# Performance work log

Measured on AMD Instinct MI355X. Metric: run time of the kernel, lower is better.

Reference implementation:

```python
import math
import jax, jax.numpy as jnp
from jax import lax

D_MODEL = 1024
BATCH = 2
SEQ = 16384
DEPTH = 4

N_MIXERS = 4
EPS = 1e-6
CONV_WIDTH = 1024
CONV_K = 3
FOX_HEADS = 8
FOX_HEAD_DIM = 128
FOX_WIDTH = FOX_HEADS * FOX_HEAD_DIM
Q_BLOCK = 128
GDN_HEADS = 8
GDN_HEAD_DIM = 128
GDN_WIDTH = GDN_HEADS * GDN_HEAD_DIM
GDN_CONV_K = 4
GDN_CHUNK = 64
SWA_HEADS = 16
SWA_KV_HEADS = 4
SWA_GROUP = SWA_HEADS // SWA_KV_HEADS
SWA_HEAD_DIM = 64
SWA_WIDTH = SWA_HEADS * SWA_HEAD_DIM
SWA_KV_WIDTH = SWA_KV_HEADS * SWA_HEAD_DIM
WINDOW = 128
ROPE_THETA = 10000.0

N_CONV_LAYERS = (DEPTH + 3) // 4
N_FOX_LAYERS = (DEPTH + 2) // 4
N_GDN_LAYERS = (DEPTH + 1) // 4
N_SWA_LAYERS = DEPTH // 4


def rms_norm(x, w):
    x32 = x.astype(jnp.float32)
    y = x32 * lax.rsqrt(jnp.mean(x32 * x32, axis=-1, keepdims=True) + EPS)
    return (y * w.astype(jnp.float32)).astype(x.dtype)


def causal_conv(u, w):
    K = w.shape[0]
    S = u.shape[1]
    up = jnp.pad(u, ((0, 0), (K - 1, 0), (0, 0)))
    out = up[:, 0:S] * w[0]
    for k in range(1, K):
        out = out + up[:, k:k + S] * w[k]
    return out


def rope(x, positions):
    d = x.shape[-1]
    half = d // 2
    inv_freq = ROPE_THETA ** (-jnp.arange(half, dtype=jnp.float32) / half)
    ang = positions.astype(jnp.float32)[..., None] * inv_freq
    cos = jnp.cos(ang)[:, :, None, :]
    sin = jnp.sin(ang)[:, :, None, :]
    x32 = x.astype(jnp.float32)
    x1, x2 = x32[..., :half], x32[..., half:]
    return jnp.concatenate([x1 * cos - x2 * sin, x2 * cos + x1 * sin], axis=-1).astype(x.dtype)


def conv_mixer(h, w_in, w_conv, w_out):
    proj = h @ w_in
    b_gate, c_gate, v, z = jnp.split(proj, 4, axis=-1)
    y = b_gate * causal_conv(c_gate * v, w_conv)
    return (y * jax.nn.silu(z)) @ w_out


def fox_mixer(h, w_in, b_f, w_out):
    B_, S, _ = h.shape
    H, d = FOX_HEADS, FOX_HEAD_DIM
    proj = h @ w_in
    q, k, v, z, f_logit = jnp.split(proj, [FOX_WIDTH, 2 * FOX_WIDTH, 3 * FOX_WIDTH, 4 * FOX_WIDTH], axis=-1)
    q = q.reshape(B_, S, H, d)
    k = k.reshape(B_, S, H, d)
    v = v.reshape(B_, S, H, d)
    log_f = jax.nn.log_sigmoid((f_logit + b_f).astype(jnp.float32))
    c = jnp.cumsum(log_f, axis=1)
    c_keys = c.transpose(0, 2, 1)
    nblk = S // Q_BLOCK
    q_blocks = q.reshape(B_, nblk, Q_BLOCK, H, d).transpose(1, 0, 2, 3, 4)
    c_blocks = c.reshape(B_, nblk, Q_BLOCK, H).transpose(1, 0, 3, 2)
    scale = 1.0 / math.sqrt(d)
    k_pos = jnp.arange(S)

    def block(args):
        i, q_i, c_i = args
        s = jnp.einsum('bqhd,bkhd->bhqk', q_i, k).astype(jnp.float32) * scale
        decay = c_i[..., :, None] - c_keys[:, :, None, :]
        q_pos = i * Q_BLOCK + jnp.arange(Q_BLOCK)
        mask = k_pos[None, :] <= q_pos[:, None]
        logits = jnp.where(mask, s + decay, -jnp.inf)
        p = jax.nn.softmax(logits, axis=-1)
        return jnp.einsum('bhqk,bkhd->bqhd', p.astype(v.dtype), v)

    o = lax.map(block, (jnp.arange(nblk), q_blocks, c_blocks))
    o = o.transpose(1, 0, 2, 3, 4).reshape(B_, S, FOX_WIDTH)
    return (o * jax.nn.silu(z)) @ w_out


def chunk_gated_delta(q, k, v, g, beta):
    B_, S, H, dk = q.shape
    dv = v.shape[-1]
    C = GDN_CHUNK
    n = S // C
    f32 = jnp.float32

    def chunks(t):
        return t.astype(f32).reshape(B_, n, C, H, -1).transpose(0, 3, 1, 2, 4)

    q, k, v = chunks(q), chunks(k), chunks(v)
    beta = beta.astype(f32).reshape(B_, n, C, H).transpose(0, 3, 1, 2)
    g_cum = jnp.cumsum(g.astype(f32).reshape(B_, n, C, H).transpose(0, 3, 1, 2), axis=-1)
    k_beta = k * beta[..., None]
    v_beta = v * beta[..., None]
    idx = jnp.arange(C)
    causal = idx[:, None] >= idx[None, :]
    strict = idx[:, None] > idx[None, :]
    diff = g_cum[..., :, None] - g_cum[..., None, :]
    decay = jnp.where(causal, jnp.exp(jnp.where(causal, diff, 0.0)), 0.0)
    L = jnp.where(strict, jnp.einsum('bhnid,bhnjd->bhnij', k_beta, k) * decay, 0.0)
    eye = jnp.eye(C, dtype=f32)
    T = lax.linalg.triangular_solve(eye + L, jnp.broadcast_to(eye, L.shape), left_side=True, lower=True, unit_diagonal=True)
    u = T @ v_beta
    w = T @ (k_beta * jnp.exp(g_cum)[..., None])
    qk = jnp.where(causal, jnp.einsum('bhnid,bhnjd->bhnij', q, k) * decay, 0.0)
    g_last = g_cum[..., -1]
    k_dec = k * jnp.exp(g_last[..., None] - g_cum)[..., None]
    q_dec = q * jnp.exp(g_cum)[..., None]

    def to_scan(t):
        return jnp.moveaxis(t, 2, 0)

    def step(state, xs):
        qd, kd, u_c, w_c, qk_c, gl = xs
        v_new = u_c - w_c @ state
        o = qd @ state + qk_c @ v_new
        state = state * jnp.exp(gl)[..., None, None] + jnp.einsum('bhck,bhcv->bhkv', kd, v_new)
        return state, o

    state0 = jnp.zeros((B_, H, dk, dv), f32)
    xs = (to_scan(q_dec), to_scan(k_dec), to_scan(u), to_scan(w), to_scan(qk), to_scan(g_last))
    _, o = lax.scan(step, state0, xs)
    return o.transpose(1, 0, 3, 2, 4).reshape(B_, S, H, dv)


def gdn_mixer(h, w_in, w_conv, a_log, dt_bias, w_onorm, w_out):
    B_, S, _ = h.shape
    H, d = GDN_HEADS, GDN_HEAD_DIM
    proj = h @ w_in
    qkv, z, beta_logit, a_logit = jnp.split(proj, [3 * GDN_WIDTH, 4 * GDN_WIDTH, 4 * GDN_WIDTH + H], axis=-1)
    qkv = jax.nn.silu(causal_conv(qkv, w_conv))
    q, k, v = jnp.split(qkv, 3, axis=-1)
    q = q.reshape(B_, S, H, d).astype(jnp.float32)
    k = k.reshape(B_, S, H, d).astype(jnp.float32)
    v = v.reshape(B_, S, H, d)
    q = q * lax.rsqrt(jnp.sum(q * q, axis=-1, keepdims=True) + EPS) * (1.0 / math.sqrt(d))
    k = k * lax.rsqrt(jnp.sum(k * k, axis=-1, keepdims=True) + EPS)
    beta = jax.nn.sigmoid(beta_logit.astype(jnp.float32))
    g = -jnp.exp(a_log.astype(jnp.float32)) * jax.nn.softplus(a_logit.astype(jnp.float32) + dt_bias.astype(jnp.float32))
    o = chunk_gated_delta(q, k, v, g, beta)
    o = o * lax.rsqrt(jnp.mean(o * o, axis=-1, keepdims=True) + EPS) * w_onorm.astype(jnp.float32)
    o = o.reshape(B_, S, GDN_WIDTH).astype(h.dtype)
    return (o * jax.nn.silu(z)) @ w_out


def swa_mixer(h, positions, w_in, sinks, w_out):
    B_, S, _ = h.shape
    Hk, G, d = SWA_KV_HEADS, SWA_GROUP, SWA_HEAD_DIM
    proj = h @ w_in
    q, k, v, z = jnp.split(proj, [SWA_WIDTH, SWA_WIDTH + SWA_KV_WIDTH, SWA_WIDTH + 2 * SWA_KV_WIDTH], axis=-1)
    q = rope(q.reshape(B_, S, SWA_HEADS, d), positions)
    k = rope(k.reshape(B_, S, Hk, d), positions)
    v = v.reshape(B_, S, Hk, d)
    W = WINDOW
    nblk = S // W
    qb = q.reshape(B_, nblk, W, Hk, G, d)

    def band(t):
        tb = t.reshape(B_, nblk, W, Hk, d)
        prev = jnp.pad(tb, ((0, 0), (1, 0), (0, 0), (0, 0), (0, 0)))[:, :-1]
        return jnp.concatenate([prev, tb], axis=2)

    kk, vv = band(k), band(v)
    s = jnp.einsum('bnqhgd,bnkhd->bnhgqk', qb, kk).astype(jnp.float32) * (1.0 / math.sqrt(d))
    q_idx = jnp.arange(W)[:, None] + W
    k_idx = jnp.arange(2 * W)[None, :]
    rel = q_idx - k_idx
    blk = jnp.arange(nblk)[:, None, None]
    mask = (rel >= 0) & (rel < WINDOW) & (blk * W + k_idx - W >= 0)
    logits = jnp.where(mask[None, :, None, None, :, :], s, -jnp.inf)
    sink = sinks.astype(jnp.float32).reshape(1, 1, Hk, G, 1, 1)
    m = jnp.maximum(jnp.max(logits, axis=-1, keepdims=True), sink)
    e = jnp.exp(logits - m)
    p = e / (jnp.sum(e, axis=-1, keepdims=True) + jnp.exp(sink - m))
    o = jnp.einsum('bnhgqk,bnkhd->bnqhgd', p.astype(vv.dtype), vv).reshape(B_, S, SWA_WIDTH)
    return (o * jax.nn.silu(z)) @ w_out


def setup_inputs(seed: int = 0) -> dict:
    key = jax.random.key(seed)
    ks = jax.random.split(key, 24)
    f32 = jnp.float32
    D = D_MODEL

    def lin(k, shape):
        return jax.random.normal(k, shape, f32) * (shape[-2] ** -0.5)

    x = jax.random.normal(ks[0], (BATCH, SEQ, D), f32)
    offset = jax.random.randint(ks[1], (BATCH, 1), 0, 1024, dtype=jnp.int32)
    positions = offset + jnp.arange(SEQ, dtype=jnp.int32)[None, :]
    norm_w = 1.0 + 0.1 * jax.random.normal(ks[2], (DEPTH, D), f32)
    final_norm_w = 1.0 + 0.1 * jax.random.normal(ks[3], (D,), f32)
    conv_w_in = lin(ks[4], (N_CONV_LAYERS, D, 4 * CONV_WIDTH))
    conv_w_conv = jax.random.normal(ks[5], (N_CONV_LAYERS, CONV_K, CONV_WIDTH), f32) * (CONV_K ** -0.5)
    conv_w_out = lin(ks[6], (N_CONV_LAYERS, CONV_WIDTH, D))
    fox_w_in = lin(ks[7], (N_FOX_LAYERS, D, 4 * FOX_WIDTH + FOX_HEADS))
    fox_b_f = jax.random.uniform(ks[8], (N_FOX_LAYERS, FOX_HEADS), f32, 1.0, 5.0)
    fox_w_out = lin(ks[9], (N_FOX_LAYERS, FOX_WIDTH, D))
    gdn_w_in = lin(ks[10], (N_GDN_LAYERS, D, 4 * GDN_WIDTH + 2 * GDN_HEADS))
    gdn_w_conv = jax.random.normal(ks[11], (N_GDN_LAYERS, GDN_CONV_K, 3 * GDN_WIDTH), f32) * (GDN_CONV_K ** -0.5)
    gdn_a_log = jnp.log(jax.random.uniform(ks[12], (N_GDN_LAYERS, GDN_HEADS), f32, 1.0, 16.0))
    dt = jnp.exp(jax.random.uniform(ks[13], (N_GDN_LAYERS, GDN_HEADS), f32, math.log(1e-3), math.log(1e-1)))
    gdn_dt_bias = dt + jnp.log(-jnp.expm1(-dt))
    gdn_norm_w = 1.0 + 0.1 * jax.random.normal(ks[14], (N_GDN_LAYERS, GDN_HEAD_DIM), f32)
# ... rest of the reference not shown
```

## Files before the change

### kernel.hip

```cpp
#include <hip/hip_runtime.h>
#include <hip/hip_cooperative_groups.h>
#include <cstdio>
#include <cstdint>
namespace cg = cooperative_groups;

#define DI __device__ __forceinline__
#define LAS __attribute__((address_space(3)))
#define GAS __attribute__((address_space(1)))
typedef unsigned short bf16;
typedef unsigned v4u __attribute__((ext_vector_type(4)));
typedef unsigned v2u __attribute__((ext_vector_type(2)));
typedef float f32x4 __attribute__((ext_vector_type(4)));
typedef float f32x16 __attribute__((ext_vector_type(16)));
typedef short bf16x8 __attribute__((ext_vector_type(8)));

constexpr int NBATCH = 2, SEQ = 16384, TT = NBATCH * SEQ, DM = 1024;
constexpr float EPS = 1e-6f;
constexpr int NWAVES = 8, NTHR = 512;
constexpr size_t MiB = 1u << 20;
constexpr size_t WS_W0I = 0, WS_W0O = 8 * MiB, WS_W1I = 10 * MiB, WS_W1O = 18 * MiB, WS_W2I = 20 * MiB, WS_W2O = 28 * MiB, WS_W3I = 30 * MiB, WS_W3O = 35 * MiB;
constexpr size_t WS_LOGF = 38 * MiB;
constexpr size_t WS_CUM = 39 * MiB;
constexpr size_t WS_GL = 40 * MiB;
constexpr size_t WS_HALO = 48 * MiB;
// ... 618 lines not shown
              for (int w = 1; w < 8; ++w) mq = fmaxf(mq, Mq[w]);
#pragma unroll
              for (int u = 0; u < 4; ++u) mk = fmaxf(mk, NRMT[((size_t)bh * 256 + lane + 64 * u) * 2 + 1]);
#pragma unroll
              for (int o = 1; o < 64; o <<= 1) mk = fmaxf(mk, __shfl_xor(mk, o));
              Bq = sqrtf(mq * mk);
              const float B2 = 2.f * Bq * 0.08838834764831845f;
              const float thr = -(30.f + B2);
              const int jc = (lane * (4 * qb)) >> 6;
              const bool live = (qb == 0) ? true : ((cref - CUM[(size_t)bh * SEQ + 64 * jc + 63]) > thr);
              const unsigned long long m = __ballot(live);
              const int fl = (m == 0ull) ? 64 : (__ffsll((long long)m) - 1);
              const int pl = fl > 0 ? fl - 1 : 0;
              jstart = (qb == 0) ? 0 : ((pl * (4 * qb)) >> 6);
              jstart = __builtin_amdgcn_readfirstlane(jstart); }
            f32x16 O[4];
#pragma unroll
            for (int dt = 0; dt < 4; ++dt)
#pragma unroll
                for (int i = 0; i < 16; ++i) O[dt][i] = 0.f;
            float m_old = -INFINITY, lsum = 0.f;
            const bf16* kg[2]; const bf16* vg[2]; int klds[2], vlds[2];
#pragma unroll
            for (int u = 0; u < 2; ++u) { const int p = tid + 512 * u;
                kg[u] = PROJ + ((size_t)b * SEQ + (p >> 4)) * 4096 + 1024 + h * 128 + 8 * (p & 15); klds[u] = (p >> 4) * 272 + (p & 15) * 16;
                vg[u] = PROJ + ((size_t)b * SEQ + (p >> 4)) * 4096 + 2048 + h * 128 + 8 * (p & 15); vlds[u] = (p >> 4) * 320 + (p & 15) * 16; }
            v4u kr[2], vr[2]; float br = 0.f;
            const int jlast = ntiles - 1;
#pragma unroll
            for (int u = 0; u < 2; ++u) { kr[u] = *(const v4u*)(kg[u] + (size_t)jlast * 64 * 4096); vr[u] = *(const v4u*)(vg[u] + (size_t)jlast * 64 * 4096); }
            if (tid < 64) br = (cref - CUM[(size_t)bh * SEQ + jlast * 64 + tid]) * SQD;
#pragma unroll
            for (int u = 0; u < 2; ++u) { *(LAS v4u*)(Kb + (jlast & 1) * FX_KB + klds[u]) = kr[u]; *(LAS v4u*)(Vb + (jlast & 1) * FX_VB + vlds[u]) = vr[u]; }
            if (tid < 64) Bs[(jlast & 1) * 64 + tid] = br;
            __syncthreads();
            for (int j = jlast; j >= jstart; --j) {
                const int cur = j & 1, nxt = cur ^ 1;
                if (j > jstart) {
#pragma unroll
                    for (int u = 0; u < 2; ++u) { kr[u] = *(const v4u*)(kg[u] + (size_t)(j - 1) * 64 * 4096); vr[u] = *(const v4u*)(vg[u] + (size_t)(j - 1) * 64 * 4096); }
                    if (tid < 64) br = (cref - CUM[(size_t)bh * SEQ + (j - 1) * 64 + tid]) * SQD;
                }
                if (64 * j <= qmin + 31) {
                    LAS unsigned char* Kc = Kb + cur * FX_KB; LAS unsigned char* Vc = Vb + cur * FX_VB; LAS float* Bc = Bs + cur * 64;
                    f32x16 S[2];
#pragma unroll
                    for (int sub = 0; sub < 2; ++sub) {
#pragma unroll
                        for (int g = 0; g < 4; ++g) { const f32x4 bv = *(const LAS f32x4*)(Bc + 32 * sub + 8 * g + 4 * hi);
                            S[sub][4 * g] = bv.x; S[sub][4 * g + 1] = bv.y; S[sub][4 * g + 2] = bv.z; S[sub][4 * g + 3] = bv.w; }
#pragma unroll
                        for (int ks = 0; ks < 8; ++ks) { const bf16x8 a = *(const LAS bf16x8*)(Kc + (32 * sub + r) * 272 + (16 * ks + 8 * hi) * 2);
                            S[sub] = MFMA32(a, Qf[ks], S[sub]); }
                    }
                    if (64 * j + 63 > qmin) {
                        const int qi = qmin + r;
#pragma unroll
                        for (int sub = 0; sub < 2; ++sub)
#pragma unroll
                            for (int i = 0; i < 16; ++i) { const int key = 64 * j + 32 * sub + crow32(i, hi); if (key > qi) S[sub][i] = -INFINITY; }
                    }
                    float mx = S[0][0];
#pragma unroll
                    for (int i = 1; i < 16; ++i) mx = fmaxf(mx, S[0][i]);
#pragma unroll
                    for (int i = 0; i < 16; ++i) mx = fmaxf(mx, S[1][i]);
                    mx = fmaxf(mx, __shfl_xor(mx, 32));
                    const float m_new = fmaxf(m_old, mx);
                    const float alpha = __builtin_amdgcn_exp2f((m_old - m_new) * c2);
                    const float nm = -m_new * c2;
                    m_old = m_new;
                    float ps = 0.f;
#pragma unroll
                    for (int sub = 0; sub < 2; ++sub)
#pragma unroll
                        for (int i = 0; i < 16; ++i) { const float p = __builtin_amdgcn_exp2f(fmaf(S[sub][i], c2, nm)); S[sub][i] = p; ps += p; }
                    lsum = lsum * alpha + ps;
                    if (!__all(alpha == 1.f)) {
#pragma unroll
                        for (int dt = 0; dt < 4; ++dt)
#pragma unroll
                            for (int i = 0; i < 16; ++i) O[dt][i] *= alpha;
                    }
                    __builtin_amdgcn_sched_barrier(0);
                    bf16x8 Pf[4];
#pragma unroll
                    for (int kk = 0; kk < 4; ++kk) { const int sub = kk >> 1, s = kk & 1; v4u w;
                        w.x = pk2(S[sub][8 * s], S[sub][8 * s + 1]); w.y = pk2(S[sub][8 * s + 2], S[sub][8 * s + 3]);
                        w.z = pk2(S[sub][8 * s + 4], S[sub][8 * s + 5]); w.w = pk2(S[sub][8 * s + 6], S[sub][8 * s + 7]);
                        Pf[kk] = __builtin_bit_cast(bf16x8, w); }
#pragma unroll
                    for (int dt = 0; dt < 4; ++dt) { __builtin_amdgcn_sched_barrier(0);
#pragma unroll
                        for (int kk = 0; kk < 4; ++kk) {
                            const LAS unsigned char* vp = Vc + (16 * kk + 4 * hi + ((lane & 15) >> 2)) * 320 + 64 * dt + 32 * ((lane >> 4) & 1) + 8 * (lane & 3);
                            const v4i16_t lo = fx_vtr(vp), hi4 = fx_vtr(vp + 8 * 320);
                            const bf16x8 a = __builtin_shufflevector(lo, hi4, 0, 1, 2, 3, 4, 5, 6, 7);
                            O[dt] = MFMA32(a, Pf[kk], O[dt]); } }
                }
                { float mm = m_old;
#pragma unroll
                  for (int o = 1; o < 32; o <<= 1) mm = fminf(mm, __shfl_xor(mm, o));
                  if (lane == 0) Ms[cur * 8 + wave] = mm; }
                if (j > jstart) {
#pragma unroll
                    for (int u = 0; u < 2; ++u) { *(LAS v4u*)(Kb + nxt * FX_KB + klds[u]) = kr[u]; *(LAS v4u*)(Vb + nxt * FX_VB + vlds[u]) = vr[u]; }
                    if (tid < 64) Bs[nxt * 64 + tid] = br;
                }
                __syncthreads();
                if (j > jstart) { float mn = Ms[cur * 8];
#pragma unroll
                    for (int w = 1; w < 8; ++w) mn = fminf(mn, Ms[cur * 8 + w]);
                    if ((Bq + Bs[nxt * 64 + 63] - mn) * 0.08838834764831845f <= -30.f) break; }
            }
            const float lt = lsum + __shfl_xor(lsum, 32);
            const float inv = 1.f / lt;
            const size_t trow = (size_t)b * SEQ + qmin + r;
#pragma unroll
            for (int dt = 0; dt < 4; ++dt)
#pragma unroll
                for (int g = 0; g < 4; ++g) { const int d = 32 * dt + 8 * g + 4 * hi;
                    const v2u z = *(const v2u*)(PROJ + trow * 4096 + 3072 + h * 128 + d);
                    const float y0 = O[dt][4 * g] * inv * silu_f(bflo(z.x)), y1 = O[dt][4 * g + 1] * inv * silu_f(bfhi(z.x));
                    const float y2 = O[dt][4 * g + 2] * inv * silu_f(bflo(z.y)), y3 = O[dt][4 * g + 3] * inv * silu_f(bfhi(z.y));
                    v2u o; o.x = pk2(y0, y1); o.y = pk2(y2, y3);
                    *(v2u*)(Y + trow * 1024 + h * 128 + d) = o; }
        }
    }
}
DI int kperm(int s, int q, int jj) { return 32 * s + 16 * (jj >> 2) + 4 * q + (jj & 3); }
DI bf16x8 pack_acc2(const f32x4& X, const f32x4& Y) { v4u w; w.x = pk2(X[0], X[1]); w.y = pk2(X[2], X[3]); w.z = pk2(Y[0], Y[1]); w.w = pk2(Y[2], Y[3]); return __builtin_bit_cast(bf16x8, w); }

DI void st16_wt(void* p, v4u v) {
    __hip_atomic_store((unsigned long long*)p, (unsigned long long)v.x | ((unsigned long long)v.y << 32), __ATOMIC_RELAXED, __HIP_MEMORY_SCOPE_AGENT);
    __hip_atomic_store((unsigned long long*)p + 1, (unsigned long long)v.z | ((unsigned long long)v.w << 32), __ATOMIC_RELAXED, __HIP_MEMORY_SCOPE_AGENT);
}
template <bool DRY>
DI void gdn_prep_phase(bf16* PROJ, bf16* DRYBUF, const bf16* HALO, const float* wconv, const float* BETA, const float* GG, unsigned char* EX, float* GL, unsigned* FLAG,
                       LAS unsigned char* lds, int bid, int G, int FIRST, int tid, int wave, int lane) {
    LAS bf16* QB = (LAS bf16*)lds; LAS bf16* KB = (LAS bf16*)(lds + 17408); LAS bf16* VBt = (LAS bf16*)(lds + 34816);
    LAS float* Lm = (LAS float*)(lds + 52224); LAS float* Tm = (LAS float*)(lds + 68864); LAS float* QKm = (LAS float*)(lds + 85504);
    LAS float* gcS = (LAS float*)(lds + 102144); LAS float* btS = (LAS float*)(lds + 102400); LAS float* Mt = (LAS float*)(lds + 102656);
    LAS float* Wc = (LAS float*)(lds + 119296);
    int hcur = -1;
    for (int e0 = bid - FIRST; e0 < 4096; e0 += G - FIRST) {
        const int bh = e0 & 15, n = e0 >> 4, it = bh * 256 + n, b = bh >> 3, h = bh & 7;
        const size_t t0 = (size_t)b * SEQ + 64 * n;
        if (tid < 64) { float gv = GG[(t0 + tid) * 8 + h]; btS[tid] = BETA[(t0 + tid) * 8 + h];
#pragma unroll
            for (int o = 1; o < 64; o <<= 1) { const float tv = __shfl_up(gv, o); if (lane >= o) gv += tv; }
            gcS[tid] = gv; }
        for (int e = tid; e < 6 * 256; e += NTHR) { const int bq = e >> 8, r = (e >> 4) & 15, c = e & 15;
            const int bi = (bq < 3) ? 0 : (bq < 5 ? 1 : 2), bj = (bq < 3) ? bq + 1 : (bq < 5 ? bq - 1 : 3);
            Tm[(16 * bi + r) * 65 + 16 * bj + c] = 0.f; }
        if (h != hcur) {
            __syncthreads();
            for (int i2 = tid; i2 < 4 * 3 * 128; i2 += NTHR) { const int kk = i2 / 384, rem = i2 - kk * 384; Wc[i2] = wconv[kk * 3072 + (rem >> 7) * 1024 + h * 128 + (rem & 127)]; }
            hcur = h;
            __syncthreads();
        }
#pragma unroll 1
        for (int rnd = 0; rnd < 2; ++rnd) {
        v4u PV[3][4];
#pragma unroll
        for (int s3 = 0; s3 < 3; ++s3) {
            const int idx = wave * 6 + rnd * 3 + s3, mat = idx >> 4, rg = idx & 15;
            const int row = 4 * rg + (lane >> 4), oct = lane & 15, colg = mat * 1024 + h * 128 + 8 * oct;
#pragma unroll
            for (int kk = 0; kk < 4; ++kk) {
                const int rr = row - 3 + kk;
                v4u v = (v4u){0u, 0u, 0u, 0u};
                if (rr >= 0) v = *(const v4u*)(PROJ + (t0 + rr) * 4096 + colg);
                else if (n > 0) v = *(const v4u*)(HALO + ((size_t)(b * 256 + n - 1) * 3 + (rr + 3)) * 3072 + colg);
                PV[s3][kk] = v; }
        }
#pragma unroll
        for (int s3 = 0; s3 < 3; ++s3) {
            const int idx = wave * 6 + rnd * 3 + s3, mat = idx >> 4, rg = idx & 15;
            const int row = 4 * rg + (lane >> 4), oct = lane & 15;
            float a[8];
#pragma unroll
            for (int e = 0; e < 8; ++e) a[e] = 0.f;
#pragma unroll
            for (int kk = 0; kk < 4; ++kk) {
                const v4u v = PV[s3][kk];
                const f32x4 w0 = *(const LAS f32x4*)(Wc + (kk * 3 + mat) * 128 + 8 * oct), w1 = *(const LAS f32x4*)(Wc + (kk * 3 + mat) * 128 + 8 * oct + 4);
                a[0] += w0.x * bflo(v.x); a[1] += w0.y * bfhi(v.x); a[2] += w0.z * bflo(v.y); a[3] += w0.w * bfhi(v.y);
                a[4] += w1.x * bflo(v.z); a[5] += w1.y * bfhi(v.z); a[6] += w1.z * bflo(v.w); a[7] += w1.w * bfhi(v.w);
            }
            float ss = 0.f;
#pragma unroll
            for (int e = 0; e < 8; ++e) { a[e] = silu_f(a[e]); ss += a[e] * a[e]; }
            ss += __shfl_xor(ss, 1); ss += __shfl_xor(ss, 2); ss += __shfl_xor(ss, 4); ss += __shfl_xor(ss, 8);
            float rs = 1.f;
            if (mat == 0) rs = rsqrtf(ss + EPS) * 0.08838834764831845f; else if (mat == 1) rs = rsqrtf(ss + EPS);
            v4u o; o.x = pk2(a[0] * rs, a[1] * rs); o.y = pk2(a[2] * rs, a[3] * rs); o.z = pk2(a[4] * rs, a[5] * rs); o.w = pk2(a[6] * rs, a[7] * rs);
            LAS bf16* dst = (mat == 0 ? QB : (mat == 1 ? KB : VBt)) + row * 136 + 8 * oct;
            *(LAS v4u*)dst = o;
        }
        }
        __syncthreads();
        { const int isq = wave >> 2, m = wave & 3, r16 = lane & 15, q = lane >> 4;
          LAS bf16* As = isq ? QB : KB;
          bf16x8 af[4];
#pragma unroll
          for (int s = 0; s < 4; ++s) af[s] = *(const LAS bf16x8*)(As + (16 * m + r16) * 136 + 32 * s + 8 * q);
#pragma unroll
          for (int nt = 0; nt < 4; ++nt) { f32x4 acc = (f32x4){0.f, 0.f, 0.f, 0.f};
#pragma unroll
              for (int s = 0; s < 4; ++s) { const bf16x8 bfr = *(const LAS bf16x8*)(KB + (16 * nt + r16) * 136 + 32 * s + 8 * q); acc = MFMA16(af[s], bfr, acc); }
#pragma unroll
              for (int jj = 0; jj < 4; ++jj) { const int i = 16 * m + 4 * q + jj, j = 16 * nt + r16;
                  const float dec = __expf(fminf(gcS[i] - gcS[j], 0.f));
                  if (!isq) Lm[i * 65 + j] = (i > j) ? acc[jj] * btS[i] * dec : 0.f;
                  else QKm[i * 65 + j] = (i >= j) ? acc[jj] * dec : 0.f; } }
        }
        __syncthreads();
        const float gl = gcS[63];
        if (wave == 0) {
            const int blk = lane >> 4, col = lane & 15; const LAS float* Lb = Lm + (16 * blk) * 65 + 16 * blk;
            float t[16];
#pragma unroll
            for (int r = 0; r < 16; ++r) { float a = (r == col) ? 1.f : 0.f;
#pragma unroll
                for (int x = 0; x < r; ++x) a -= Lb[r * 65 + x] * t[x];
                t[r] = a; }
#pragma unroll
            for (int r = 0; r < 16; ++r) Tm[(16 * blk + r) * 65 + 16 * blk + col] = t[r];
        } else {
#pragma unroll 1
            for (int p0 = tid - 64; p0 < 4608; p0 += 448) {
                const int sect = p0 >> 10, p = p0 & 1023, l = p & 63, f = p >> 6, q = l >> 4, r16 = l & 15;
                v4u o;
                bf16* dst;
                if (sect == 0) {
                    const int m = f >> 2, s = f & 3, i = 16 * m + r16, c0 = 32 * s + 4 * q;
                    LAS bf16* src = QB + i * 136 + c0;
                    const v2u x0 = *(const LAS v2u*)src, x1 = *(const LAS v2u*)(src + 16);
                    const float sc = __expf(gcS[i]);
                    o.x = pk2(bflo(x0.x) * sc, bfhi(x0.x) * sc); o.y = pk2(bflo(x0.y) * sc, bfhi(x0.y) * sc);
                    o.z = pk2(bflo(x1.x) * sc, bfhi(x1.x) * sc); o.w = pk2(bflo(x1.y) * sc, bfhi(x1.y) * sc);
                    dst = PROJ + (t0 + (p >> 4)) * 4096 + h * 128 + (p & 15) * 8;
                } else if (sect == 1) {
                    o = *(const LAS v4u*)(KB + (p >> 4) * 136 + (p & 15) * 8);
                    dst = PROJ + (t0 + (p >> 4)) * 4096 + 1024 + h * 128 + (p & 15) * 8;
                } else if (sect == 2) {
                    const int w = p >> 7, ll = (p & 127) >> 1, half = p & 1; float y[8];
#pragma unroll
                    for (int jj = 0; jj < 8; ++jj) { const int m = half * 2 + (jj >> 2), rowi = 16 * m + 4 * (ll >> 4) + (jj & 3);
                        y[jj] = bf2f(VBt[rowi * 136 + 16 * w + (ll & 15)]) * btS[rowi]; }
                    o.x = pk2(y[0], y[1]); o.y = pk2(y[2], y[3]); o.z = pk2(y[4], y[5]); o.w = pk2(y[6], y[7]);
                    dst = PROJ + (t0 + (p >> 4)) * 4096 + 2048 + h * 128 + (p & 15) * 8;
                } else if (sect == 3) {
                    if (p >= 32) continue;
                    float y[4];
#pragma unroll
                    for (int jj = 0; jj < 4; ++jj) { const int i = 4 * (p & 15) + jj; y[jj] = (p < 16) ? -btS[i] * __expf(gcS[i]) : __expf(gl - gcS[i]); }
                    o.x = __builtin_bit_cast(unsigned, y[0]); o.y = __builtin_bit_cast(unsigned, y[1]); o.z = __builtin_bit_cast(unsigned, y[2]); o.w = __builtin_bit_cast(unsigned, y[3]);
                    dst = (bf16*)(EX + (size_t)it * 32768 + p * 16);
                } else {
                    const int m = f >> 1, s = f & 1, i = 16 * m + r16; float y[8];
#pragma unroll
                    for (int jj = 0; jj < 8; ++jj) y[jj] = QKm[i * 65 + kperm(s, q, jj)];
                    o.x = pk2(y[0], y[1]); o.y = pk2(y[2], y[3]); o.z = pk2(y[4], y[5]); o.w = pk2(y[6], y[7]);
                    dst = (bf16*)(EX + (size_t)it * 32768 + 24576 + p * 16);
                }
                if (DRY) { dst = DRYBUF + (size_t)(it & 255) * 40960 + p0 * 8; *(v4u*)dst = o; } else st16_wt(dst, o);
            }
        }
        __syncthreads();
#pragma unroll
        for (int d = 1; d <= 3; ++d) {
            const int nel = (4 - d) * 256;
            for (int e = tid; e < nel; e += NTHR) { const int bj = e >> 8, r = (e >> 4) & 15, c = e & 15, bi = bj + d;
                const LAS float* Lr = Lm + (16 * bi + r) * 65; const LAS float* Tc = Tm + 16 * bj + c; float a = 0.f;
#pragma unroll
                for (int yy = 0; yy < 16 * d; ++yy) { const int y = 16 * bj + yy; a += Lr[y] * Tc[y * 65]; }
                Mt[(16 * bi + r) * 65 + 16 * bj + c] = a; }
            __syncthreads();
            for (int e = tid; e < nel; e += NTHR) { const int bj = e >> 8, r = (e >> 4) & 15, c = e & 15, bi = bj + d;
                const LAS float* Dr = Tm + (16 * bi + r) * 65 + 16 * bi; const LAS float* Mc = Mt + (16 * bi) * 65 + 16 * bj + c; float a = 0.f;
#pragma unroll
                for (int x = 0; x < 16; ++x) a += Dr[x] * Mc[x * 65];
                Tm[(16 * bi + r) * 65 + 16 * bj + c] = -a; }
            __syncthreads();
        }
        { const int p = tid, l = p & 63, f = p >> 6, q = l >> 4, r16 = l & 15, m = f >> 1, s = f & 1, i = 16 * m + r16; float y[8];
#pragma unroll
          for (int jj = 0; jj < 8; ++jj) y[jj] = Tm[i * 65 + kperm(s, q, jj)];
          v4u o; o.x = pk2(y[0], y[1]); o.y = pk2(y[2], y[3]); o.z = pk2(y[4], y[5]); o.w = pk2(y[6], y[7]);
          if (DRY) *(v4u*)(DRYBUF + (size_t)(it & 255) * 40960 + 36864 + p * 8) = o; else st16_wt(EX + (size_t)it * 32768 + 16384 + p * 16, o);
          if (tid == 0 && !DRY) __hip_atomic_store(GL + it, __expf(gl), __ATOMIC_RELAXED, __HIP_MEMORY_SCOPE_AGENT); }
        asm volatile("s_waitcnt vmcnt(0)" ::: "memory");
        __syncthreads();
        if (tid == 0 && !DRY) __hip_atomic_store(FLAG + it, 1u, __ATOMIC_RELAXED, __HIP_MEMORY_SCOPE_AGENT);
    }
}

constexpr int GS_BUF = 57344;
constexpr int GS_QA = 18432, GS_SC = 34816, GS_TA = 36864, GS_QK = 45056, GS_VB = 53248;
DI void gdn_scan_phase(const bf16* PROJ, const unsigned char* EX, const float* GL, const unsigned* FLAG, bf16* ORAW, LAS unsigned char* lds, int bid, int tid, int wave, int lane) {
    if (bid >= 64) return;
    const int bh = bid >> 2, sub = bid & 3, b = bh >> 3, h = bh & 7, q = lane >> 4, r16 = lane & 15;
    LAS unsigned char* OB = lds + 2 * GS_BUF;
    LAS float* GLs = (LAS float*)(lds + 2 * GS_BUF + 8192);
    if (wave >= 2) {
        const int g = (wave - 2) >> 1, i = tid & 127, rowi = i >> 4, pc = i & 15;
        v4u R0[9], R1[9], R2[9]; float G0, G1, G2;
#define GS_LD(R_, G_, n_) do { G_ = GL[bh * 256 + (n_)]; const size_t t0_ = (size_t)b * SEQ + 64 * (n_); const unsigned char* ex_ = EX + (size_t)(bh * 256 + (n_)) * 32768; \
        _Pragma("unroll") for (int u = 0; u < 9; ++u) { const int c = g + 3 * u; const int k = c < 17 ? c : c + 7; \
            const unsigned char* base_; size_t stride_; \
            if (k < 8) { base_ = (const unsigned char*)(PROJ + (t0_ + 8 * k) * 4096 + 1024 + h * 128); stride_ = 8192; } \
            else if (k < 16) { base_ = (const unsigned char*)(PROJ + (t0_ + 8 * (k - 8)) * 4096 + h * 128); stride_ = 8192; } \
            else if (k < 32) { base_ = ex_ + (size_t)(k - 16) * 2048; stride_ = 256; } \
            else { base_ = (const unsigned char*)(PROJ + (t0_ + 8 * (2 * sub + (k - 32))) * 4096 + 2048 + h * 128); stride_ = 8192; } \
            R_[u] = *(const v4u*)(base_ + (size_t)rowi * stride_ + pc * 16); } } while (0)
#define GS_ST(R_, G_, n_, buf_) do { if (g == 0 && i == 0) GLs[(n_)] = G_; _Pragma("unroll") for (int u = 0; u < 9; ++u) { const int c = g + 3 * u; const int k = c < 17 ? c : c + 7; \
            int d_; if (k < 8) d_ = (8 * k + rowi) * 288 + pc * 16; else if (k < 16) d_ = GS_QA + (k - 8) * 2048 + i * 16; else if (k == 16) d_ = GS_SC + i * 16; \
            else if (k < 28) d_ = GS_TA + (k - 24) * 2048 + i * 16; else if (k < 32) d_ = GS_QK + (k - 28) * 2048 + i * 16; else d_ = GS_VB + (k - 32) * 2048 + i * 16; \
            *(LAS v4u*)((buf_) + d_) = R_[u]; } } while (0)
#define GS_OUT(n_) do { if (g == 2) { const size_t t0_ = (size_t)b * SEQ + 64 * (n_); \
        _Pragma("unroll") for (int u = 0; u < 2; ++u) { const int p = i + 128 * u, row = p >> 2, c = p & 3; \
            const v4u v = *(const LAS v4u*)(OB + ((n_) & 1) * 4096 + row * 64 + c * 16); \
            *(v4u*)(ORAW + (t0_ + row) * 1024 + h * 128 + 32 * sub + 8 * c) = v; } } } while (0)
        __syncthreads();
        GS_LD(R0, G0, 0); GS_LD(R1, G1, 1); GS_LD(R2, G2, 2);
        GS_ST(R0, G0, 0, lds);
        __syncthreads();
#define GS_STEP(n_, Rst_, Gst_, Rld_, Gld_) do { if ((n_) < 256) { if ((n_) + 3 < 256) GS_LD(Rld_, Gld_, (n_) + 3); if ((n_) >= 1) GS_OUT((n_) - 1); \
            if ((n_) + 1 < 256) GS_ST(Rst_, Gst_, (n_) + 1, lds + (((n_) + 1) & 1) * GS_BUF); __syncthreads(); } } while (0)
#pragma unroll 1
        for (int n = 0; n < 258; n += 3) {
            GS_STEP(n, R1, G1, R0, G0);
            GS_STEP(n + 1, R2, G2, R1, G1);
            GS_STEP(n + 2, R0, G0, R2, G2);
        }
        GS_OUT(255);
#undef GS_LD
#undef GS_ST
#undef GS_OUT
#undef GS_STEP
        return;
    }
    f32x4 S[8];
#pragma unroll
    for (int i = 0; i < 8; ++i) S[i] = (f32x4){0.f, 0.f, 0.f, 0.f};
    const unsigned* fl = FLAG + bh * 256;
#define GS_POLL(c_) do { unsigned sp_ = 0; while (__builtin_amdgcn_readfirstlane(__hip_atomic_load(fl + (c_), __ATOMIC_RELAXED, __HIP_MEMORY_SCOPE_AGENT)) == 0u) { __builtin_amdgcn_s_sleep(2); if (++sp_ > (1u << 22)) break; } } while (0)
    if (wave == 0) { GS_POLL(0); GS_POLL(1); GS_POLL(2); GS_POLL(3); __builtin_amdgcn_fence(__ATOMIC_ACQUIRE, "agent"); asm volatile("s_waitcnt vmcnt(0)" ::: "memory"); }
    __syncthreads();
    __syncthreads();
#pragma unroll 1
    for (int n = 0; n < 256; ++n) {
        LAS unsigned char* buf = lds + (n & 1) * GS_BUF;
        const float egl = GLs[n];
        unsigned fnext = 1u;
        if (wave == 0 && n + 4 < 256) fnext = __hip_atomic_load(fl + n + 4, __ATOMIC_RELAXED, __HIP_MEMORY_SCOPE_AGENT);
        f32x4 rhs[4];
        { const v4u vb0 = *(const LAS v4u*)(buf + GS_VB + wave * 2048 + lane * 32), vb1 = *(const LAS v4u*)(buf + GS_VB + wave * 2048 + lane * 32 + 16);
          rhs[0] = (f32x4){bflo(vb0.x), bfhi(vb0.x), bflo(vb0.y), bfhi(vb0.y)}; rhs[1] = (f32x4){bflo(vb0.z), bfhi(vb0.z), bflo(vb0.w), bfhi(vb0.w)};
          rhs[2] = (f32x4){bflo(vb1.x), bfhi(vb1.x), bflo(vb1.y), bfhi(vb1.y)}; rhs[3] = (f32x4){bflo(vb1.z), bfhi(vb1.z), bflo(vb1.w), bfhi(vb1.w)}; }
        bf16x8 Sb[4];
#pragma unroll
        for (int s = 0; s < 4; ++s) Sb[s] = pack_acc2(S[2 * s], S[2 * s + 1]);
        f32x4 tk[4];
#pragma unroll
        for (int m = 0; m < 4; ++m) tk[m] = (f32x4){0.f, 0.f, 0.f, 0.f};
#pragma unroll
        for (int s = 0; s < 4; ++s)
#pragma unroll
            for (int m = 0; m < 4; ++m) { const LAS unsigned char* kp = buf + (16 * m + r16) * 288 + (32 * s + 4 * q) * 2;
                const v2u lo = *(const LAS v2u*)kp, hi2 = *(const LAS v2u*)(kp + 32);
                v4u w; w.x = lo.x; w.y = lo.y; w.z = hi2.x; w.w = hi2.y;
                tk[m] = MFMA16(__builtin_bit_cast(bf16x8, w), Sb[s], tk[m]); }
#pragma unroll
        for (int m = 0; m < 4; ++m) { const f32x4 sc1 = *(const LAS f32x4*)(buf + GS_SC + (16 * m + 4 * q) * 4); rhs[m] = rhs[m] + sc1 * tk[m]; }
        bf16x8 Rb[2];
#pragma unroll
        for (int s = 0; s < 2; ++s) Rb[s] = pack_acc2(rhs[2 * s], rhs[2 * s + 1]);
        f32x4 vn[4];
#pragma unroll
        for (int m = 0; m < 4; ++m) vn[m] = (f32x4){0.f, 0.f, 0.f, 0.f};
#pragma unroll
        for (int s = 0; s < 2; ++s)
#pragma unroll
            for (int m = 0; m < 4; ++m) { const bf16x8 a = *(const LAS bf16x8*)(buf + GS_TA + (m * 2 + s) * 1024 + lane * 16); vn[m] = MFMA16(a, Rb[s], vn[m]); }
        bf16x8 Vb[2];
#pragma unroll
        for (int s = 0; s < 2; ++s) Vb[s] = pack_acc2(vn[2 * s], vn[2 * s + 1]);
        bf16x8 Vs[2];
        { f32x4 vsc[4];
#pragma unroll
          for (int m = 0; m < 4; ++m) { const f32x4 sc2 = *(const LAS f32x4*)(buf + GS_SC + 256 + (16 * m + 4 * q) * 4); vsc[m] = vn[m] * sc2; }
#pragma unroll
          for (int s = 0; s < 2; ++s) Vs[s] = pack_acc2(vsc[2 * s], vsc[2 * s + 1]); }
#pragma unroll
        for (int m8 = 0; m8 < 8; ++m8) S[m8] = S[m8] * egl;
#pragma unroll
        for (int s = 0; s < 2; ++s)
#pragma unroll
            for (int m8 = 0; m8 < 8; ++m8) {
                const LAS unsigned char* tp = buf + (32 * s + 4 * q + ((lane & 15) >> 2)) * 288 + 32 * m8 + 8 * (lane & 3);
                const v4i16_t lo = fx_vtr(tp), hi4 = fx_vtr(tp + 16 * 288);
                S[m8] = MFMA16(__builtin_shufflevector(lo, hi4, 0, 1, 2, 3, 4, 5, 6, 7), Vs[s], S[m8]); }
        f32x4 o[4];
#pragma unroll
        for (int m = 0; m < 4; ++m) o[m] = (f32x4){0.f, 0.f, 0.f, 0.f};
#pragma unroll
        for (int s = 0; s < 4; ++s)
#pragma unroll
            for (int m = 0; m < 4; ++m) { const bf16x8 a = *(const LAS bf16x8*)(buf + GS_QA + (m * 4 + s) * 1024 + lane * 16); o[m] = MFMA16(a, Sb[s], o[m]); }
#pragma unroll
        for (int s = 0; s < 2; ++s)
#pragma unroll
            for (int m = 0; m < 4; ++m) { const bf16x8 a = *(const LAS bf16x8*)(buf + GS_QK + (m * 2 + s) * 1024 + lane * 16); o[m] = MFMA16(a, Vb[s], o[m]); }
        { LAS bf16* ob = (LAS bf16*)(OB + (n & 1) * 4096);
#pragma unroll
          for (int m = 0; m < 4; ++m)
#pragma unroll
              for (int j = 0; j < 4; ++j) ob[(16 * m + 4 * q + j) * 32 + 16 * wave + r16] = (bf16)f2bf(o[m][j]); }
        if (wave == 0 && n + 4 < 256) { if (__builtin_amdgcn_readfirstlane(fnext) == 0u) GS_POLL(n + 4);
            __builtin_amdgcn_fence(__ATOMIC_ACQUIRE, "agent"); asm volatile("s_waitcnt vmcnt(0)" ::: "memory"); }
        __syncthreads();
    }
#undef GS_POLL
}

DI void gdn_onorm_phase(bf16* OY, const bf16* PROJ, const float* wn, float* ROPE, const int* pos, int gw, int NGW, int lane) {
    constexpr int NR = 4;
    for (int row = gw; row < TT; row += NGW) {
        if (lane < 32) { const float inv = powf(10000.f, -(float)lane * (1.f / 32.f)); const float ang = (float)pos[row] * inv; float sn, cs; sincosf(ang, &sn, &cs);
            ROPE[(size_t)row * 64 + lane] = cs; ROPE[(size_t)row * 64 + 32 + lane] = sn; } }
    float wv[16];
#pragma unroll
    for (int e = 0; e < 16; ++e) wv[e] = wn[16 * (lane & 7) + e];
    for (int row0 = gw * NR; row0 < TT; row0 += NGW * NR) {
        v4u o0[NR], o1[NR], z0[NR], z1[NR];
#pragma unroll
        for (int rr = 0; rr < NR; ++rr) { const bf16* op = OY + (size_t)(row0 + rr) * 1024 + 16 * lane; const bf16* zp = PROJ + (size_t)(row0 + rr) * 4096 + 3072 + 16 * lane;
            o0[rr] = *(const v4u*)op; o1[rr] = *(const v4u*)(op + 8); z0[rr] = *(const v4u*)zp; z1[rr] = *(const v4u*)(zp + 8); }
#pragma unroll
        for (int rr = 0; rr < NR; ++rr) {
            bf16* op = OY + (size_t)(row0 + rr) * 1024 + 16 * lane;
            float ov[16], zv[16];
#pragma unroll
            for (int e = 0; e < 4; ++e) { ov[2 * e] = bflo(o0[rr][e]); ov[2 * e + 1] = bfhi(o0[rr][e]); ov[8 + 2 * e] = bflo(o1[rr][e]); ov[8 + 2 * e + 1] = bfhi(o1[rr][e]);
                zv[2 * e] = bflo(z0[rr][e]); zv[2 * e + 1] = bfhi(z0[rr][e]); zv[8 + 2 * e] = bflo(z1[rr][e]); zv[8 + 2 * e + 1] = bfhi(z1[rr][e]); }
            float ss = 0.f;
#pragma unroll
            for (int e = 0; e < 16; ++e) ss += ov[e] * ov[e];
            ss += __shfl_xor(ss, 1); ss += __shfl_xor(ss, 2); ss += __shfl_xor(ss, 4);
            const float rs = rsqrtf(ss * (1.f / 128.f) + EPS);
            float y[16];
#pragma unroll
            for (int e = 0; e < 16; ++e) y[e] = ov[e] * rs * wv[e] * silu_f(zv[e]);
            v4u a, c; a.x = pk2(y[0], y[1]); a.y = pk2(y[2], y[3]); a.z = pk2(y[4], y[5]); a.w = pk2(y[6], y[7]);
            c.x = pk2(y[8], y[9]); c.y = pk2(y[10], y[11]); c.z = pk2(y[12], y[13]); c.w = pk2(y[14], y[15]);
            *(v4u*)op = a; *(v4u*)(op + 8) = c;
        }
    }
}
DI void swa_phase(const bf16* PROJ, const float* ROPE, const float* sinks, bf16* Y, LAS unsigned char* lds, int bid, int G, int tid, int wave, int lane) {
    LAS bf16* Ks = (LAS bf16*)lds;
    LAS bf16* Vs = (LAS bf16*)(lds + 36864);
    const int r = lane & 31, hi = lane >> 5;
    const float LOG2E = 1.4426950408889634f, c2 = 0.125f * LOG2E;
    for (int it = bid; it < 1024; it += G) {
        const int hk = it & 3, nb = (it >> 2) & 127, b = it >> 9;
        const long tb0 = (long)b * SEQ + (long)(nb - 1) * 128;
#pragma unroll
        for (int u = 0; u < 2; ++u) { const int p = tid + 512 * u, kk = p >> 2, o = p & 3;
            v4u w1 = (v4u){0u, 0u, 0u, 0u}, w2 = (v4u){0u, 0u, 0u, 0u};
            if (nb > 0 || kk >= 128) {
                const size_t t = (size_t)(tb0 + kk);
                const bf16* kp = PROJ + t * 2560 + 1024 + hk * 64 + 8 * o;
                const v4u a = *(const v4u*)kp, c = *(const v4u*)(kp + 32);
                const f32x4 cs0 = *(const f32x4*)(ROPE + t * 64 + 8 * o), cs1 = *(const f32x4*)(ROPE + t * 64 + 8 * o + 4);
                const f32x4 sn0 = *(const f32x4*)(ROPE + t * 64 + 32 + 8 * o), sn1 = *(const f32x4*)(ROPE + t * 64 + 32 + 8 * o + 4);
                float x1[8], x2[8], cs[8], sn[8];
#pragma unroll
                for (int e = 0; e < 4; ++e) { x1[2 * e] = bflo(a[e]); x1[2 * e + 1] = bfhi(a[e]); x2[2 * e] = bflo(c[e]); x2[2 * e + 1] = bfhi(c[e]);
                    cs[e] = cs0[e]; cs[4 + e] = cs1[e]; sn[e] = sn0[e]; sn[4 + e] = sn1[e]; }
                float y1[8], y2[8];
#pragma unroll
                for (int e = 0; e < 8; ++e) { y1[e] = x1[e] * cs[e] - x2[e] * sn[e]; y2[e] = x2[e] * cs[e] + x1[e] * sn[e]; }
                w1.x = pk2(y1[0], y1[1]); w1.y = pk2(y1[2], y1[3]); w1.z = pk2(y1[4], y1[5]); w1.w = pk2(y1[6], y1[7]);
                w2.x = pk2(y2[0], y2[1]); w2.y = pk2(y2[2], y2[3]); w2.z = pk2(y2[4], y2[5]); w2.w = pk2(y2[6], y2[7]);
            }
            *(LAS v4u*)(Ks + kk * 72 + 8 * o) = w1; *(LAS v4u*)(Ks + kk * 72 + 32 + 8 * o) = w2; }
#pragma unroll
        for (int u = 0; u < 4; ++u) { const int p = tid + 512 * u, kk = p >> 3, o8 = p & 7;
            v4u v = (v4u){0u, 0u, 0u, 0u};
            if (nb > 0 || kk >= 128) v = *(const v4u*)(PROJ + (size_t)(tb0 + kk) * 2560 + 1280 + hk * 64 + 8 * o8);
            const int pos = (kk & ~15) + perm16(kk & 15);
            LAS bf16* d = Vs + (8 * o8) * 264 + pos;
            d[0] = (bf16)(v.x & 0xffffu); d[264] = (bf16)(v.x >> 16); d[2 * 264] = (bf16)(v.y & 0xffffu); d[3 * 264] = (bf16)(v.y >> 16);
            d[4 * 264] = (bf16)(v.z & 0xffffu); d[5 * 264] = (bf16)(v.z >> 16); d[6 * 264] = (bf16)(v.w & 0xffffu); d[7 * 264] = (bf16)(v.w >> 16); }
        __syncthreads();
        const int g = wave >> 1, qh = wave & 1, head = hk * 4 + g;
        const float sink2 = sinks[head] * LOG2E;
        for (int sb = 0; sb < 2; ++sb) {
            const int qs = 64 * qh + 32 * sb, qi = qs + r, tbase = qs >> 5;
            const size_t t = (size_t)b * SEQ + (size_t)nb * 128 + qi;
            bf16x8 Qf[4];
// ... 212 lines not shown
```

Baseline: 2.502 ms.

## Skip zero triangular tiles in GDN chunk exchange and batch flag polling

The GDN prep phase now skips writing the strictly-upper (zero) 16x16 sub-blocks of the T and QK triangular matrices and packs the remaining tiles via a slot map. The scan phase loads fewer tiles and skips the corresponding MFMAs. The scan's readiness polling moves from one flag per step (4 chunks ahead) to four flags every fourth step (8 ahead), reducing poll/fence overhead. Sched barriers in the FoX PV loop are also removed to give the compiler freedom. The tile-index remapping is intricate and could misplace data if the slot mapping is wrong.

```diff
diff --git a/kernel.hip b/kernel.hip
--- a/kernel.hip
+++ b/kernel.hip
@@ -724,7 +724,6 @@
 #pragma unroll
                             for (int i = 0; i < 16; ++i) O[dt][i] *= alpha;
                     }
-                    __builtin_amdgcn_sched_barrier(0);
                     bf16x8 Pf[4];
 #pragma unroll
                     for (int kk = 0; kk < 4; ++kk) { const int sub = kk >> 1, s = kk & 1; v4u w;
@@ -732,7 +731,7 @@
                         w.z = pk2(S[sub][8 * s + 4], S[sub][8 * s + 5]); w.w = pk2(S[sub][8 * s + 6], S[sub][8 * s + 7]);
                         Pf[kk] = __builtin_bit_cast(bf16x8, w); }
 #pragma unroll
-                    for (int dt = 0; dt < 4; ++dt) { __builtin_amdgcn_sched_barrier(0);
+                    for (int dt = 0; dt < 4; ++dt) {
 #pragma unroll
                         for (int kk = 0; kk < 4; ++kk) {
                             const LAS unsigned char* vp = Vc + (16 * kk + 4 * hi + ((lane & 15) >> 2)) * 320 + 64 * dt + 32 * ((lane >> 4) & 1) + 8 * (lane & 3);
@@ -770,6 +769,7 @@
         }
     }
 }
+DI constexpr int tq_slot(int f) { return f == 0 ? 0 : (f == 2 ? 1 : f - 2); }
 DI int kperm(int s, int q, int jj) { return 32 * s + 16 * (jj >> 2) + 4 * q + (jj & 3); }
 DI bf16x8 pack_acc2(const f32x4& X, const f32x4& Y) { v4u w; w.x = pk2(X[0], X[1]); w.y = pk2(X[2], X[3]); w.z = pk2(Y[0], Y[1]); w.w = pk2(Y[2], Y[3]); return __builtin_bit_cast(bf16x8, w); }
 
@@ -842,6 +842,9 @@
         }
         }
         __syncthreads();
+#ifdef PREP_DBL_GRAM
+        for (int rep = 0; rep < 3; ++rep)
+#endif
         { const int isq = wave >> 2, m = wave & 3, r16 = lane & 15, q = lane >> 4;
           LAS bf16* As = isq ? QB : KB;
           bf16x8 af[4];
@@ -905,7 +908,8 @@
 #pragma unroll
                     for (int jj = 0; jj < 8; ++jj) y[jj] = QKm[i * 65 + kperm(s, q, jj)];
                     o.x = pk2(y[0], y[1]); o.y = pk2(y[2], y[3]); o.z = pk2(y[4], y[5]); o.w = pk2(y[6], y[7]);
-                    dst = (bf16*)(EX + (size_t)it * 32768 + 24576 + p * 16);
+                    if (f == 1 || f == 3) continue;
+                    dst = (bf16*)(EX + (size_t)it * 32768 + 24576 + tq_slot(f) * 1024 + l * 16);
                 }
                 if (DRY) { dst = DRYBUF + (size_t)(it & 255) * 40960 + p0 * 8; *(v4u*)dst = o; } else st16_wt(dst, o);
             }
@@ -931,7 +935,7 @@
 #pragma unroll
           for (int jj = 0; jj < 8; ++jj) y[jj] = Tm[i * 65 + kperm(s, q, jj)];
           v4u o; o.x = pk2(y[0], y[1]); o.y = pk2(y[2], y[3]); o.z = pk2(y[4], y[5]); o.w = pk2(y[6], y[7]);
-          if (DRY) *(v4u*)(DRYBUF + (size_t)(it & 255) * 40960 + 36864 + p * 8) = o; else st16_wt(EX + (size_t)it * 32768 + 16384 + p * 16, o);
+          if (DRY) *(v4u*)(DRYBUF + (size_t)(it & 255) * 40960 + 36864 + p * 8) = o; else if (f != 1 && f != 3) st16_wt(EX + (size_t)it * 32768 + 16384 + tq_slot(f) * 1024 + l * 16, o);
           if (tid == 0 && !DRY) __hip_atomic_store(GL + it, __expf(gl), __ATOMIC_RELAXED, __HIP_MEMORY_SCOPE_AGENT); }
         asm volatile("s_waitcnt vmcnt(0)" ::: "memory");
         __syncthreads();
@@ -950,17 +954,17 @@
         const int g = (wave - 2) >> 1, i = tid & 127, rowi = i >> 4, pc = i & 15;
         v4u R0[9], R1[9], R2[9]; float G0, G1, G2;
 #define GS_LD(R_, G_, n_) do { G_ = GL[bh * 256 + (n_)]; const size_t t0_ = (size_t)b * SEQ + 64 * (n_); const unsigned char* ex_ = EX + (size_t)(bh * 256 + (n_)) * 32768; \
-        _Pragma("unroll") for (int u = 0; u < 9; ++u) { const int c = g + 3 * u; const int k = c < 17 ? c : c + 7; \
+        _Pragma("unroll") for (int u = 0; u < 9; ++u) { int c = g + 3 * u; c = c < 25 ? c : 24; const int k = c < 17 ? c : (c < 20 ? c + 7 : (c < 23 ? c + 8 : c + 9)); \
             const unsigned char* base_; size_t stride_; \
             if (k < 8) { base_ = (const unsigned char*)(PROJ + (t0_ + 8 * k) * 4096 + 1024 + h * 128); stride_ = 8192; } \
             else if (k < 16) { base_ = (const unsigned char*)(PROJ + (t0_ + 8 * (k - 8)) * 4096 + h * 128); stride_ = 8192; } \
             else if (k < 32) { base_ = ex_ + (size_t)(k - 16) * 2048; stride_ = 256; } \
             else { base_ = (const unsigned char*)(PROJ + (t0_ + 8 * (2 * sub + (k - 32))) * 4096 + 2048 + h * 128); stride_ = 8192; } \
             R_[u] = *(const v4u*)(base_ + (size_t)rowi * stride_ + pc * 16); } } while (0)
-#define GS_ST(R_, G_, n_, buf_) do { if (g == 0 && i == 0) GLs[(n_)] = G_; _Pragma("unroll") for (int u = 0; u < 9; ++u) { const int c = g + 3 * u; const int k = c < 17 ? c : c + 7; \
+#define GS_ST(R_, G_, n_, buf_) do { if (g == 0 && i == 0) GLs[(n_)] = G_; _Pragma("unroll") for (int u = 0; u < 9; ++u) { const int c = g + 3 * u; const int k = c < 17 ? c : (c < 20 ? c + 7 : (c < 23 ? c + 8 : c + 9)); \
             int d_; if (k < 8) d_ = (8 * k + rowi) * 288 + pc * 16; else if (k < 16) d_ = GS_QA + (k - 8) * 2048 + i * 16; else if (k == 16) d_ = GS_SC + i * 16; \
             else if (k < 28) d_ = GS_TA + (k - 24) * 2048 + i * 16; else if (k < 32) d_ = GS_QK + (k - 28) * 2048 + i * 16; else d_ = GS_VB + (k - 32) * 2048 + i * 16; \
-            *(LAS v4u*)((buf_) + d_) = R_[u]; } } while (0)
+            if (c < 25) *(LAS v4u*)((buf_) + d_) = R_[u]; } } while (0)
 #define GS_OUT(n_) do { if (g == 2) { const size_t t0_ = (size_t)b * SEQ + 64 * (n_); \
         _Pragma("unroll") for (int u = 0; u < 2; ++u) { const int p = i + 128 * u, row = p >> 2, c = p & 3; \
             const v4u v = *(const LAS v4u*)(OB + ((n_) & 1) * 4096 + row * 64 + c * 16); \
@@ -989,15 +993,17 @@
     for (int i = 0; i < 8; ++i) S[i] = (f32x4){0.f, 0.f, 0.f, 0.f};
     const unsigned* fl = FLAG + bh * 256;
 #define GS_POLL(c_) do { unsigned sp_ = 0; while (__builtin_amdgcn_readfirstlane(__hip_atomic_load(fl + (c_), __ATOMIC_RELAXED, __HIP_MEMORY_SCOPE_AGENT)) == 0u) { __builtin_amdgcn_s_sleep(2); if (++sp_ > (1u << 22)) break; } } while (0)
-    if (wave == 0) { GS_POLL(0); GS_POLL(1); GS_POLL(2); GS_POLL(3); __builtin_amdgcn_fence(__ATOMIC_ACQUIRE, "agent"); asm volatile("s_waitcnt vmcnt(0)" ::: "memory"); }
+    if (wave == 0) { GS_POLL(0); GS_POLL(1); GS_POLL(2); GS_POLL(3); GS_POLL(4); GS_POLL(5); GS_POLL(6); GS_POLL(7); __builtin_amdgcn_fence(__ATOMIC_ACQUIRE, "agent"); asm volatile("s_waitcnt vmcnt(0)" ::: "memory"); }
     __syncthreads();
     __syncthreads();
 #pragma unroll 1
     for (int n = 0; n < 256; ++n) {
         LAS unsigned char* buf = lds + (n & 1) * GS_BUF;
         const float egl = GLs[n];
-        unsigned fnext = 1u;
-        if (wave == 0 && n + 4 < 256) fnext = __hip_atomic_load(fl + n + 4, __ATOMIC_RELAXED, __HIP_MEMORY_SCOPE_AGENT);
+        const bool pollstep = (wave == 0) && ((n & 3) == 0) && (n + 8 < 256);
+        unsigned fn0 = 1u, fn1 = 1u, fn2 = 1u, fn3 = 1u;
+        if (pollstep) { fn0 = __hip_atomic_load(fl + n + 8, __ATOMIC_RELAXED, __HIP_MEMORY_SCOPE_AGENT); fn1 = __hip_atomic_load(fl + n + 9, __ATOMIC_RELAXED, __HIP_MEMORY_SCOPE_AGENT);
+            fn2 = __hip_atomic_load(fl + n + 10, __ATOMIC_RELAXED, __HIP_MEMORY_SCOPE_AGENT); fn3 = __hip_atomic_load(fl + n + 11, __ATOMIC_RELAXED, __HIP_MEMORY_SCOPE_AGENT); }
         f32x4 rhs[4];
         { const v4u vb0 = *(const LAS v4u*)(buf + GS_VB + wave * 2048 + lane * 32), vb1 = *(const LAS v4u*)(buf + GS_VB + wave * 2048 + lane * 32 + 16);
           rhs[0] = (f32x4){bflo(vb0.x), bfhi(vb0.x), bflo(vb0.y), bfhi(vb0.y)}; rhs[1] = (f32x4){bflo(vb0.z), bfhi(vb0.z), bflo(vb0.w), bfhi(vb0.w)};
@@ -1026,7 +1032,7 @@
 #pragma unroll
         for (int s = 0; s < 2; ++s)
 #pragma unroll
-            for (int m = 0; m < 4; ++m) { const bf16x8 a = *(const LAS bf16x8*)(buf + GS_TA + (m * 2 + s) * 1024 + lane * 16); vn[m] = MFMA16(a, Rb[s], vn[m]); }
+            for (int m = 0; m < 4; ++m) { if (s == 1 && m < 2) continue; const bf16x8 a = *(const LAS bf16x8*)(buf + GS_TA + tq_slot(m * 2 + s) * 1024 + lane * 16); vn[m] = MFMA16(a, Rb[s], vn[m]); }
         bf16x8 Vb[2];
 #pragma unroll
         for (int s = 0; s < 2; ++s) Vb[s] = pack_acc2(vn[2 * s], vn[2 * s + 1]);
@@ -1055,13 +1061,14 @@
 #pragma unroll
         for (int s = 0; s < 2; ++s)
 #pragma unroll
-            for (int m = 0; m < 4; ++m) { const bf16x8 a = *(const LAS bf16x8*)(buf + GS_QK + (m * 2 + s) * 1024 + lane * 16); o[m] = MFMA16(a, Vb[s], o[m]); }
+            for (int m = 0; m < 4; ++m) { if (s == 1 && m < 2) continue; const bf16x8 a = *(const LAS bf16x8*)(buf + GS_QK + tq_slot(m * 2 + s) * 1024 + lane * 16); o[m] = MFMA16(a, Vb[s], o[m]); }
         { LAS bf16* ob = (LAS bf16*)(OB + (n & 1) * 4096);
 #pragma unroll
           for (int m = 0; m < 4; ++m)
 #pragma unroll
               for (int j = 0; j < 4; ++j) ob[(16 * m + 4 * q + j) * 32 + 16 * wave + r16] = (bf16)f2bf(o[m][j]); }
-        if (wave == 0 && n + 4 < 256) { if (__builtin_amdgcn_readfirstlane(fnext) == 0u) GS_POLL(n + 4);
+        if (pollstep) { if (__builtin_amdgcn_readfirstlane(fn0) == 0u) GS_POLL(n + 8); if (__builtin_amdgcn_readfirstlane(fn1) == 0u) GS_POLL(n + 9);
+            if (__builtin_amdgcn_readfirstlane(fn2) == 0u) GS_POLL(n + 10); if (__builtin_amdgcn_readfirstlane(fn3) == 0u) GS_POLL(n + 11);
             __builtin_amdgcn_fence(__ATOMIC_ACQUIRE, "agent"); asm volatile("s_waitcnt vmcnt(0)" ::: "memory"); }
         __syncthreads();
     }
```

Measured after the change: 2.462 ms. About the same (-1.6%).
